# Performance work log

Measured on AMD Instinct MI355X. Metric: run time of the kernel, lower is better.

## Reference

```python
import math
import jax
import jax.numpy as jnp
from jax import lax
import numpy as np

D_MODEL = 1024
BATCH = 4
SEQ = 4096
DEPTH = 2

CTX_LEN = 256
GRID_W = 64
D_MIX = 2 * D_MODEL
W_BR = D_MIX // 4
NORM_EPS = 1e-6

HY_ORDER = 2
HY_EMB = 33
HY_BANDS = (HY_EMB - 1) // 2
HY_HID = 64
HY_SHORT = 3
HY_TARGET = 1e-2
HY_MIN_DECAY = math.log(HY_TARGET) / 1.5
HY_MAX_DECAY = math.log(HY_TARGET) / 0.3
HY_EPS = 1e-6

RG_HEADS = 8
RG_HD = W_BR // RG_HEADS
RG_C = 8.0
RG_CONV = 4

HG_DK = 128
HG_HEADS = W_BR // HG_DK
HG_CHUNK = 64

M2_HD = 64
M2_HEADS = W_BR // M2_HD
M2_GROUPS = 2
M2_STATE = 128
M2_CONV = 4
M2_CHUNK = 64
M2_XBC = W_BR + 2 * M2_GROUPS * M2_STATE

PIECES = (3 * W_BR, W_BR, W_BR, W_BR, W_BR, W_BR, W_BR, W_BR, W_BR, M2_XBC, M2_HEADS, W_BR)
IN_COLS = sum(PIECES)
SPLIT_IDX = tuple(int(v) for v in np.cumsum(PIECES)[:-1])


def rmsnorm(x, w):
    xf = x.astype(jnp.float32)
    y = xf * lax.rsqrt(jnp.mean(xf * xf, axis=-1, keepdims=True) + NORM_EPS)
    return (y * w.astype(jnp.float32)).astype(x.dtype)


def dwconv(x, w, b, pad_lo, pad_hi):
    y = lax.conv_general_dilated(x, w.astype(x.dtype)[:, None, :], window_strides=(1,),
                                 padding=[(pad_lo, pad_hi)],
                                 dimension_numbers=('NWC', 'WIO', 'NWC'),
                                 feature_group_count=x.shape[-1])
    return y + b.astype(x.dtype)


def to_colmajor(a, rows):
    b, n, ch = a.shape
    return a.reshape(b, rows, GRID_W, ch).transpose(0, 2, 1, 3).reshape(b, n, ch)


def from_colmajor(a, rows):
    b, n, ch = a.shape
    return a.reshape(b, GRID_W, rows, ch).transpose(0, 2, 1, 3).reshape(b, n, ch)


def bidir(dir_fn, ctx_fwd, lat_fwd, ctx_bwd, lat_bwd, state0, p_fwd, p_bwd):
    rev = lambda t: tuple(jnp.flip(a, 1) for a in t)
    yc_f, s_f = dir_fn(*ctx_fwd, state0, *p_fwd)
    yl_f, _ = dir_fn(*lat_fwd, s_f, *p_fwd)
    yc_b, s_b = dir_fn(*rev(ctx_bwd), state0, *p_bwd)
    yl_b, _ = dir_fn(*rev(lat_bwd), s_b, *p_bwd)
    return yc_f + jnp.flip(yc_b, 1), yl_f + jnp.flip(yl_b, 1)


def hyena_filters(n, w1, b1, w2, b2, w3, freq):
    f32 = jnp.float32
    t = jnp.linspace(0.0, 1.0, n, dtype=f32)[:, None]
    bands = jnp.linspace(1e-4, HY_BANDS - 1, HY_BANDS, dtype=f32)[None]
    ang = (2.0 * math.pi / n) * jnp.arange(n, dtype=f32)[:, None] * bands
    z = jnp.concatenate([t, jnp.cos(ang), -jnp.sin(ang)], axis=-1)
    fr = freq.astype(f32)
    h = jnp.sin(fr * (z @ w1.astype(f32) + b1.astype(f32)))
    h = jnp.sin(fr * (h @ w2.astype(f32) + b2.astype(f32)))
    h = (h @ w3.astype(f32)).reshape(n, HY_ORDER, 2, W_BR)
    deltas = jnp.abs(jnp.linspace(HY_MIN_DECAY, HY_MAX_DECAY, W_BR, dtype=f32))
    return h * jnp.exp(-t[:, :, None, None] * deltas)


def two_sided_kernel(h_fwd, h_bwd):
    k = jnp.concatenate([h_fwd, jnp.zeros_like(h_fwd[:1]), jnp.flip(h_bwd[1:], 0)], axis=0)
    return k / (jnp.sum(jnp.abs(k), axis=0, keepdims=True) + HY_EPS)


def fft_conv(u, k):
    n = u.shape[1]
    y = jnp.fft.irfft(jnp.fft.rfft(u, n=2 * n, axis=1) * jnp.fft.rfft(k, axis=0), n=2 * n, axis=1)
    return y[:, :n]


def hyena_mix(u, conv_w, conv_b, w1, b1, w2, b2, w3, freq, skip):
    n = u.shape[1]
    u = dwconv(u, conv_w, conv_b, HY_SHORT // 2, HY_SHORT // 2).astype(jnp.float32)
    v, x1, x2 = jnp.split(u, 3, axis=-1)
    h = hyena_filters(n, w1, b1, w2, b2, w3, freq)
    z = v
    for o, xg in enumerate((x1, x2)):
        k = two_sided_kernel(h[:, o, 0], h[:, o, 1])
        z = xg * (fft_conv(z, k) + skip[o].astype(jnp.float32) * z)
    return z


def _lin_combine(e1, e2):
    a1, b1 = e1
    a2, b2 = e2
    return a1 * a2, a2 * b1 + b2


def rglru_dir(x, h0, conv_w, conv_b, wa, ba, wx, bx, lam):
    f32 = jnp.float32
    bn, n, _ = x.shape
    xc = dwconv(x, conv_w, conv_b, RG_CONV - 1, 0).astype(f32)
    xh = xc.reshape(bn, n, RG_HEADS, RG_HD)
    r = jax.nn.sigmoid(jnp.einsum('blhi,hij->blhj', xh, wa.astype(f32)).reshape(bn, n, W_BR) + ba.astype(f32))
    gi = jax.nn.sigmoid(jnp.einsum('blhi,hij->blhj', xh, wx.astype(f32)).reshape(bn, n, W_BR) + bx.astype(f32))
    log_a = -RG_C * r * jax.nn.softplus(-lam.astype(f32))
    a = jnp.exp(log_a)
    b = jnp.sqrt(-jnp.expm1(2.0 * log_a)) * (gi * xc)
    a_cum, h = lax.associative_scan(_lin_combine, (a, b), axis=1)
    h = h + a_cum * h0[:, None]
    return h, h[:, -1]


def gla_chunked(q, k, v, log_f, s0):
    bn, n, nh, _ = q.shape
    dv = v.shape[-1]
    nc = n // HG_CHUNK
    to_chunks = lambda a: a.reshape(bn, nc, HG_CHUNK, nh, a.shape[-1]).transpose(1, 0, 3, 2, 4)
    mask = jnp.tril(jnp.ones((HG_CHUNK, HG_CHUNK), dtype=bool))[:, :, None]

    def step(s, inp):
        qc, kc, vc, lf = inp
        g = jnp.cumsum(lf, axis=2)
        o_inter = jnp.einsum('bhtd,bhde->bhte', qc * jnp.exp(g), s)
        diff = g[:, :, :, None, :] - g[:, :, None, :, :]
        decay = jnp.exp(jnp.where(mask, diff, -jnp.inf))
        att = jnp.einsum('bhtd,bhsd,bhtsd->bhts', qc, kc, decay)
        o = o_inter + jnp.einsum('bhts,bhse->bhte', att, vc)
        g_last = g[:, :, -1]
        s = jnp.exp(g_last)[..., None] * s + jnp.einsum('bhsd,bhse->bhde', kc * jnp.exp(g_last[:, :, None] - g), vc)
        return s, o

    s_last, o = lax.scan(step, s0, (to_chunks(q), to_chunks(k), to_chunks(v), to_chunks(log_f)))
    return o.transpose(1, 0, 3, 2, 4).reshape(bn, n, nh, dv), s_last


def hgrn2_dir(q, f_logit, v, s0, lb):
    f32 = jnp.float32
    bn, n, _ = q.shape
    lb = lb.astype(f32)
    z = f_logit.astype(f32)
    f = lb + (1.0 - lb) * jax.nn.sigmoid(z)
    k = (1.0 - lb) * jax.nn.sigmoid(-z)
    heads = lambda a: a.reshape(bn, n, HG_HEADS, HG_DK)
    return gla_chunked(heads(q.astype(f32) * HG_DK ** -0.5), heads(k), heads(v.astype(f32)),
                       heads(jnp.log(f)), s0)


def segsum(a):
    cs = jnp.cumsum(a, axis=-1)
    t = a.shape[-1]
    mask = jnp.tril(jnp.ones((t, t), dtype=bool))
    return jnp.where(mask, cs[..., :, None] - cs[..., None, :], -jnp.inf)


def ssd_chunked(xdt, adt, bm, cm, h0):
    bn, n, nh, hp = xdt.shape
    nc = n // M2_CHUNK
    X = xdt.reshape(bn, nc, M2_CHUNK, nh, hp)
    Bc = bm.reshape(bn, nc, M2_CHUNK, nh, M2_STATE)
    Cc = cm.reshape(bn, nc, M2_CHUNK, nh, M2_STATE)
    A = adt.reshape(bn, nc, M2_CHUNK, nh).transpose(0, 3, 1, 2)
    A_cum = jnp.cumsum(A, axis=-1)
    y_diag = jnp.einsum('bclhn,bcshn,bhcls,bcshp->bclhp', Cc, Bc, jnp.exp(segsum(A)), X)
    decay_states = jnp.exp(A_cum[..., -1:] - A_cum)
    states = jnp.einsum('bclhn,bhcl,bclhp->bchpn', Bc, decay_states, X)
    states = jnp.concatenate([h0[:, None], states], axis=1)
    chunk_decay = jnp.exp(segsum(jnp.pad(A_cum[..., -1], ((0, 0), (0, 0), (1, 0)))))
    states = jnp.einsum('bhzc,bchpn->bzhpn', chunk_decay, states)
    y_off = jnp.einsum('bclhn,bchpn,bhcl->bclhp', Cc, states[:, :-1], jnp.exp(A_cum))
    return (y_diag + y_off).reshape(bn, n, nh, hp), states[:, -1]


def ssd_dir(xbc, dt_raw, h0, conv_w, conv_b, dt_bias, a_log, d_skip):
    f32 = jnp.float32
    bn, n, _ = xbc.shape
    xbc = jax.nn.silu(dwconv(xbc, conv_w, conv_b, M2_CONV - 1, 0).astype(f32))
    xs, bm, cm = jnp.split(xbc, [W_BR, W_BR + M2_GROUPS * M2_STATE], axis=-1)
    xs = xs.reshape(bn, n, M2_HEADS, M2_HD)
    rep = M2_HEADS // M2_GROUPS
    bm = jnp.repeat(bm.reshape(bn, n, M2_GROUPS, M2_STATE), rep, axis=2)
    cm = jnp.repeat(cm.reshape(bn, n, M2_GROUPS, M2_STATE), rep, axis=2)
    dt = jax.nn.softplus(dt_raw.astype(f32) + dt_bias.astype(f32))
    a = -jnp.exp(a_log.astype(f32))
    y, h_last = ssd_chunked(xs * dt[..., None], dt * a, bm, cm, h0)
    return y + d_skip.astype(f32)[:, None] * xs, h_last


def head_rmsnorm(o, w):
    o = o * lax.rsqrt(jnp.mean(o * o, axis=-1, keepdims=True) + NORM_EPS)
    return o.reshape(o.shape[0], o.shape[1], -1) * w.astype(jnp.float32)


def merge_branches(u, y_hy, y_rg, y_hg, y_m2, hg_norm_w, m2_norm_w, w_out):
    f32 = jnp.float32
    bn, n = u[0].shape[:2]
    gate = lambda g: jax.nn.silu(g.astype(f32))
    b_hy = y_hy * gate(u[1])
    b_rg = y_rg * gate(u[3])
    b_hg = head_rmsnorm(y_hg, hg_norm_w) * gate(u[8])
    m2 = (y_m2.reshape(bn, n, W_BR) * gate(u[11])).reshape(bn, n, M2_GROUPS, W_BR // M2_GROUPS)
    b_m2 = (m2 * lax.rsqrt(jnp.mean(m2 * m2, axis=-1, keepdims=True) + NORM_EPS)).reshape(bn, n, W_BR) * m2_norm_w.astype(f32)
    y = jnp.concatenate([b_hy, b_rg, b_hg, b_m2], axis=-1).astype(u[0].dtype)
    return y @ w_out


def setup_inputs(seed: int = 0) -> dict:
    key = jax.random.key(seed)
    ks = iter(jax.random.split(key, 48))
    f32 = jnp.float32
    nrm = lambda shape, scale: scale * jax.random.normal(next(ks), shape, f32)
    D, W, X, L = D_MODEL, W_BR, M2_XBC, DEPTH
    ac = jax.random.uniform(next(ks), (L, 2, W), f32, 0.9, 0.999)
    a = ac ** (1.0 / RG_C)
    rg_lam = jnp.log(a) - jnp.log1p(-a)
    dt = jnp.exp(jax.random.uniform(next(ks), (L, 2, M2_HEADS), f32, math.log(1e-3), math.log(1e-1)))
    m2_dt_bias = dt + jnp.log(-jnp.expm1(-dt))
    m2_a_log = jnp.log(jax.random.uniform(next(ks), (L, 2, M2_HEADS), f32, 1.0, 16.0))
    return {
        'x': nrm((BATCH, SEQ, D), 1.0),
        'c': nrm((BATCH, D), 1.0),
        'ctx': nrm((BATCH, CTX_LEN, D), 1.0),
        'c_ctx': nrm((D,), 1.0),
        'w_mod': nrm((L, D, 3 * D), 0.5 * D ** -0.5),
        'b_mod': nrm((L, 3 * D), 0.02),
# ... rest of the reference not shown
```

## Files before the change

kernel.hip:

```cpp
#include <hip/hip_runtime.h>
#include <hip/hip_bf16.h>
#include <hip/hip_cooperative_groups.h>
#include <cstdio>
#include <cstdint>
namespace cg = cooperative_groups;

typedef unsigned short u16;
using bf16x8 = __attribute__((ext_vector_type(8))) short;
using f32x16 = __attribute__((ext_vector_type(16))) float;

#define NTOK 17408
#define NLAT 16384
#define UW 4096
#define EPS 1e-6f

#ifndef PROBE_DUP
#define PROBE_DUP 0
#endif
#ifndef EN_HY
#define EN_HY 1
#endif
#ifndef EN_RG
#define EN_RG 1
#endif
// ... 1174 lines not shown
typedef uint4 __attribute__((aligned(4))) uint4_a4;
__device__ __forceinline__ bf16x8 ld_win8(const u16* base, int y, uint32_t sh) {
  const uint32_t* wp = (const uint32_t*)base + (y >> 1);
  uint4 w = *(const uint4_a4*)wp;
  uint32_t w4 = wp[4];
  FragU f;
  f.u[0] = __builtin_amdgcn_alignbit(w.y, w.x, sh);
  f.u[1] = __builtin_amdgcn_alignbit(w.z, w.y, sh);
  f.u[2] = __builtin_amdgcn_alignbit(w.w, w.z, sh);
  f.u[3] = __builtin_amdgcn_alignbit(w4, w.w, sh);
  return f.v;
}

__device__ __forceinline__ void hy_conv3x8(const u16* col, int t8, int n, float w0, float w1, float w2, float bias, float* out) {
  float f[8]; unpack8(*(const uint4*)(col + t8), f);
  float prev = (t8 > 0) ? bf2f(col[t8 - 1]) : 0.f;
  float next = (t8 + 8 < n) ? bf2f(col[t8 + 8]) : 0.f;
#pragma unroll
  for (int j = 0; j < 8; ++j) {
    float a = (j == 0) ? prev : f[j - 1];
    float cnx = (j == 7) ? next : f[j + 1];
    out[j] = bias + w0 * a + w1 * f[j] + w2 * cnx;
  }
}

#define ZB 5128
#define ZJ 80
#define ZI(B, T) ((B) * ZB + ((T) >> 6) * ZJ + ((T) & 63))
__device__ __forceinline__ void hy_task(const P& p, int l, int c, float* sm) {
  int tid = threadIdx.x; asm volatile("" : "+v"(tid)); const int wave = tid >> 6, lane = tid & 63;
  const int r = lane & 31, h = lane >> 5;
  u16* krr = (u16*)sm;
  u16* zs = krr + 8192 + 64;
  float* red = (float*)(zs + 4 * ZB);
  const u16* UT = p.U;
  const float* cwp = p.hy_conv_w + (size_t)l * 3 * 1536;
  const float* cbp = p.hy_conv_b + (size_t)l * 1536;
  for (int o = 0; o < 2; ++o) {
    const u16* K = p.KF + (size_t)(o * 512 + c) * 8192;
    float asum = 0.f;
#pragma unroll
    for (int i = 0; i < 4; ++i) {
      int idx = (tid + 256 * i) * 8;
      uint4 v = *(const uint4*)(K + idx);
      *(uint4*)(krr + idx) = v;
      float f[8]; unpack8(v, f);
#pragma unroll
      for (int j = 0; j < 8; ++j) asum += fabsf(f[j]);
    }
    asum = wave_sum(asum);
    if (lane == 0) red[wave] = asum;
    if (o == 0) {
      const float w0 = cwp[c], w1 = cwp[1536 + c], w2 = cwp[3072 + c], bs = cbp[c];
#pragma unroll 2
      for (int e = tid; e < 2048; e += 256) {
        int b = e >> 9, t8 = (e & 511) * 8;
        float f[8];
        hy_conv3x8(UT + (size_t)c * NTOK + b * 4096, t8, 4096, w0, w1, w2, bs, f);
        *(uint4*)(zs + ZI(b, t8)) = pack8(f);
      }
    }
    __syncthreads();
    const float scale = 1.f / (red[0] + red[1] + red[2] + red[3] + 1e-6f);
    const float skip = p.hy_skip[(l * 2 + o) * 512 + c];
    f32x16 acc[2][2];
#pragma unroll
    for (int a = 0; a < 2; ++a)
#pragma unroll
      for (int b = 0; b < 2; ++b)
#pragma unroll
        for (int q = 0; q < 16; ++q) acc[a][b][q] = 0.f;
    const int I0 = wave * 16;
    const int Il0 = I0 + (r >> 2), Il1 = I0 + 8 + (r >> 2);
    const u16* zb = zs + (r & 3) * ZB + 8 * h;
    const int ybase = 4096 - r + 8 * h + 48;
    bf16x8 F0, F1, F2, F3, F4, F5;
    const uint32_t ysh = (uint32_t)((ybase & 1) * 16);
    {
      const int y0 = ybase - 64 * (I0 - 63);
      F0 = ld_win8(krr, y0, ysh); F1 = ld_win8(krr, y0 - 16, ysh); F2 = ld_win8(krr, y0 - 32, ysh);
      F3 = ld_win8(krr, y0 - 48, ysh); F4 = ld_win8(krr, y0 - 64, ysh); F5 = ld_win8(krr, y0 - 80, ysh);
    }
#pragma unroll 1
    for (int D = I0 - 63; D <= I0 + 15; ++D) {
      bf16x8 B0[4], B1[4];
      {
        int J0 = Il0 - D, J1 = Il1 - D;
        bool ok0 = (unsigned)J0 < 64u, ok1 = (unsigned)J1 < 64u;
        const u16* zp0 = zb + ZJ * J0; const u16* zp1 = zb + ZJ * J1;
#pragma unroll
        for (int ks = 0; ks < 4; ++ks) {
          bf16x8 z0 = {0, 0, 0, 0, 0, 0, 0, 0}, z1 = {0, 0, 0, 0, 0, 0, 0, 0};
          if (ok0) z0 = *(const bf16x8*)(zp0 + 16 * ks);
          if (ok1) z1 = *(const bf16x8*)(zp1 + 16 * ks);
          B0[ks] = z0; B1[ks] = z1;
        }
      }
      acc[0][0] = __builtin_amdgcn_mfma_f32_32x32x16_bf16(F3, B0[0], acc[0][0], 0, 0, 0);
      acc[0][1] = __builtin_amdgcn_mfma_f32_32x32x16_bf16(F3, B1[0], acc[0][1], 0, 0, 0);
      acc[1][0] = __builtin_amdgcn_mfma_f32_32x32x16_bf16(F5, B0[0], acc[1][0], 0, 0, 0);
      acc[1][1] = __builtin_amdgcn_mfma_f32_32x32x16_bf16(F5, B1[0], acc[1][1], 0, 0, 0);
      acc[0][0] = __builtin_amdgcn_mfma_f32_32x32x16_bf16(F2, B0[1], acc[0][0], 0, 0, 0);
      acc[0][1] = __builtin_amdgcn_mfma_f32_32x32x16_bf16(F2, B1[1], acc[0][1], 0, 0, 0);
      acc[1][0] = __builtin_amdgcn_mfma_f32_32x32x16_bf16(F4, B0[1], acc[1][0], 0, 0, 0);
      acc[1][1] = __builtin_amdgcn_mfma_f32_32x32x16_bf16(F4, B1[1], acc[1][1], 0, 0, 0);
      acc[0][0] = __builtin_amdgcn_mfma_f32_32x32x16_bf16(F1, B0[2], acc[0][0], 0, 0, 0);
      acc[0][1] = __builtin_amdgcn_mfma_f32_32x32x16_bf16(F1, B1[2], acc[0][1], 0, 0, 0);
      acc[1][0] = __builtin_amdgcn_mfma_f32_32x32x16_bf16(F3, B0[2], acc[1][0], 0, 0, 0);
      acc[1][1] = __builtin_amdgcn_mfma_f32_32x32x16_bf16(F3, B1[2], acc[1][1], 0, 0, 0);
      acc[0][0] = __builtin_amdgcn_mfma_f32_32x32x16_bf16(F0, B0[3], acc[0][0], 0, 0, 0);
      acc[0][1] = __builtin_amdgcn_mfma_f32_32x32x16_bf16(F0, B1[3], acc[0][1], 0, 0, 0);
      acc[1][0] = __builtin_amdgcn_mfma_f32_32x32x16_bf16(F2, B0[3], acc[1][0], 0, 0, 0);
      acc[1][1] = __builtin_amdgcn_mfma_f32_32x32x16_bf16(F2, B1[3], acc[1][1], 0, 0, 0);
      F0 = F4; F1 = F5;
      if (D < I0 + 15) {
        const int y1 = ybase - 64 * (D + 1);
        F2 = ld_win8(krr, y1 - 32, ysh); F3 = ld_win8(krr, y1 - 48, ysh);
        F4 = ld_win8(krr, y1 - 64, ysh); F5 = ld_win8(krr, y1 - 80, ysh);
      }
    }
    __syncthreads();
#pragma unroll
    for (int ni = 0; ni < 2; ++ni) {
      u16* zc = zs + (r & 3) * ZB + ZJ * (ni ? Il1 : Il0);
#pragma unroll
      for (int mi = 0; mi < 2; ++mi)
#pragma unroll
        for (int q = 0; q < 16; ++q) {
          int i = 32 * mi + (q & 3) + 8 * (q >> 2) + 4 * h;
          float zo = bf2f(zc[i]);
          zc[i] = f2bf(scale * acc[mi][ni][q] + skip * zo);
        }
    }
    __syncthreads();
    {
      const int ch = (o + 1) * 512 + c;
      const float w0 = cwp[ch], w1 = cwp[1536 + ch], w2 = cwp[3072 + ch], bs = cbp[ch];
#pragma unroll 2
      for (int e = tid; e < 2048; e += 256) {
        int b = e >> 9, t8 = (e & 511) * 8;
        float xg[8], y[8];
        hy_conv3x8(UT + (size_t)ch * NTOK + b * 4096, t8, 4096, w0, w1, w2, bs, xg);
        unpack8(*(const uint4*)(zs + ZI(b, t8)), y);
#pragma unroll
        for (int j = 0; j < 8; ++j) y[j] *= xg[j];
        if (o == 0) *(uint4*)(zs + ZI(b, t8)) = pack8(y);
        else {
          float gf[8]; unpack8(*(const uint4*)(UT + (size_t)(1536 + c) * NTOK + b * 4096 + t8), gf);
#pragma unroll
          for (int j = 0; j < 8; ++j) y[j] *= gf[j];
          *(uint4*)(p.U + (size_t)c * NTOK + b * 4096 + t8) = pack8(y);
        }
      }
    }
    __syncthreads();
  }
  if (l == 0) {
    const int t = tid;
    for (int o = 0; o < 2; ++o) {
      const u16* K = p.KFC + (size_t)(o * 512 + c) * 512;
      float asum = 0.f;
      {
        uint32_t w2 = *(const uint32_t*)(K + tid * 2);
        *(uint32_t*)(krr + tid * 2) = w2;
        asum = fabsf(bflo(w2)) + fabsf(bfhi(w2));
      }
      asum = wave_sum(asum);
      if (lane == 0) red[wave] = asum;
      if (o == 0) {
        const float w0 = cwp[c], w1 = cwp[1536 + c], w2 = cwp[3072 + c], bs = cbp[c];
        if (tid < 128) {
          int b = tid >> 5, t8 = (tid & 31) * 8;
          float f[8];
          hy_conv3x8(UT + (size_t)c * NTOK + NLAT + b * 256, t8, 256, w0, w1, w2, bs, f);
          *(uint4*)(zs + ZI(b, t8)) = pack8(f);
        }
      }
      __syncthreads();
      const float scale = 1.f / (red[0] + red[1] + red[2] + red[3] + 1e-6f);
      float a0 = 0, a1 = 0, a2 = 0, a3 = 0;
      for (int s2 = 0; s2 < 256; ++s2) {
        float kv = bf2f(krr[256 - t + s2]);
        a0 += kv * bf2f(zs[ZI(0, s2)]); a1 += kv * bf2f(zs[ZI(1, s2)]); a2 += kv * bf2f(zs[ZI(2, s2)]); a3 += kv * bf2f(zs[ZI(3, s2)]);
      }
      const float skip = p.hy_skip[(l * 2 + o) * 512 + c];
      float y[4];
      y[0] = scale * a0 + skip * bf2f(zs[ZI(0, t)]); y[1] = scale * a1 + skip * bf2f(zs[ZI(1, t)]);
      y[2] = scale * a2 + skip * bf2f(zs[ZI(2, t)]); y[3] = scale * a3 + skip * bf2f(zs[ZI(3, t)]);
      __syncthreads();
      {
        const int ch = (o + 1) * 512 + c;
        const float w0 = cwp[ch], w1 = cwp[1536 + ch], w2 = cwp[3072 + ch], bs = cbp[ch];
#pragma unroll
        for (int b = 0; b < 4; ++b) {
          const u16* col = UT + (size_t)ch * NTOK + NLAT + b * 256;
          float xg = bs + w1 * bf2f(col[t]);
          if (t > 0) xg += w0 * bf2f(col[t - 1]);
          if (t < 255) xg += w2 * bf2f(col[t + 1]);
          float zn = xg * y[b];
          if (o == 0) zs[ZI(b, t)] = f2bf(zn);
          else {
            size_t R = (size_t)NLAT + b * 256 + t;
            float gate = bf2f(UT[(size_t)(1536 + c) * NTOK + R]);
            p.U[(size_t)c * NTOK + R] = f2bf(zn * gate);
          }
        }
      }
      __syncthreads();
    }
  }
}

__device__ __forceinline__ void fin_rows(const P& p, int l, int chunk) {
  int tid = threadIdx.x; asm volatile("" : "+v"(tid)); const int wave = tid >> 6, lane = tid & 63;
  for (int rr = 0; rr < 16; ++rr) {
    int R = chunk * 64 + wave * 16 + rr;
    {
      uint4* yp = (uint4*)(p.Y2 + (size_t)R * 1024 + lane * 8);
      float o[8]; unpack8(*yp, o);
      float ss = 0;
#pragma unroll
      for (int j = 0; j < 8; ++j) ss += o[j] * o[j];
      ss += __shfl_xor(ss, 1); ss += __shfl_xor(ss, 2); ss += __shfl_xor(ss, 4); ss += __shfl_xor(ss, 8);
      float rinv = rsqrtf(ss * (1.f / 128.f) + EPS);
      float gf[8]; unpack8(*(const uint4*)(p.U + (size_t)NTOK * 2048 + (size_t)R * 2048 + 1024 + lane * 8), gf);
#pragma unroll
      for (int j = 0; j < 8; ++j) o[j] = o[j] * rinv * p.hg_norm_w[l * 512 + lane * 8 + j] * gf[j];
      *yp = pack8(o);
    }
    {
      uint4* yp = (uint4*)(p.Y2 + (size_t)R * 1024 + 512 + lane * 8);
      float o[8]; unpack8(*yp, o);
      float gf[8]; unpack8(*(const uint4*)(p.U + (size_t)NTOK * 2048 + (size_t)R * 2048 + 1536 + lane * 8), gf);
      float ss = 0;
#pragma unroll
      for (int j = 0; j < 8; ++j) { o[j] *= gf[j]; ss += o[j] * o[j]; }
      ss += __shfl_xor(ss, 1); ss += __shfl_xor(ss, 2); ss += __shfl_xor(ss, 4); ss += __shfl_xor(ss, 8); ss += __shfl_xor(ss, 16);
      float rinv = rsqrtf(ss * (1.f / 256.f) + EPS);
#pragma unroll
      for (int j = 0; j < 8; ++j) o[j] = o[j] * rinv * p.m2_norm_w[l * 512 + lane * 8 + j];
      *yp = pack8(o);
    }
  }
}

__device__ __forceinline__ void ph_mixB(const P& p, int l, int bid, int nb, float* sm) {
  for (int t = bid; t < 512 + 512; t += nb) {
    if (t < 512) { if (EN_RG) rg_task<0>(p, l, t, sm); }
    else { if (EN_HY) hy_task(p, l, t - 512, sm); }
    __syncthreads();
  }
}
__device__ __forceinline__ void hy_transpose(const P& p, int tile, u16* sm) {
  int tid = threadIdx.x; asm volatile("" : "+v"(tid));
  const int ct = tile & 7, rt = tile >> 3;
  const int c0 = ct * 64, R0 = rt * 64;
#pragma unroll
  for (int i = 0; i < 2; ++i) {
    int q = tid + 256 * i; int cc = q >> 3, seg = q & 7;
    *(uint4*)(sm + cc * 72 + seg * 8) = *(const uint4*)(p.U + (size_t)(c0 + cc) * NTOK + R0 + seg * 8);
  }
  __syncthreads();
#pragma unroll
  for (int i = 0; i < 2; ++i) {
    int q = tid + 256 * i; int rr = q >> 3, seg = q & 7;
    FragU f;
#pragma unroll
    for (int j = 0; j < 4; ++j)
      f.u[j] = (uint32_t)sm[(seg * 8 + 2 * j) * 72 + rr] | ((uint32_t)sm[(seg * 8 + 2 * j + 1) * 72 + rr] << 16);
    *(uint4*)(p.HL + (size_t)(R0 + rr) * 1024 + c0 + seg * 8) = f.q;
  }
}
__device__ __forceinline__ void ph_mixB2(const P& p, int l, int bid, int nb, float* sm) {
  const int nfin = (l == 0 ? NTOK : NLAT) / 64;
  const int ntr = nfin * 8;
  for (int t = bid; t < 512 + nfin + ntr; t += nb) {
    if (t < 512) { if (EN_RG) rg_task<1>(p, l, t, sm); }
    else if (t < 512 + nfin) fin_rows(p, l, t - 512);
    else hy_transpose(p, t - 512 - nfin, (u16*)sm);
    __syncthreads();
  }
}
__device__ __forceinline__ void ph_final(const P& p, int bid, int nb) {
  int tid = threadIdx.x; asm volatile("" : "+v"(tid)); const int wave = tid >> 6, lane = tid & 63;
  for (int R = bid * 4 + wave; R < NLAT; R += nb * 4) {
    float4* rp = (float4*)(p.out + (size_t)R * 1024);
    float4 v[4]; float ss = 0;
#pragma unroll
    for (int i = 0; i < 4; ++i) {
      v[i] = rp[lane + i * 64];
      ss += v[i].x * v[i].x + v[i].y * v[i].y + v[i].z * v[i].z + v[i].w * v[i].w;
    }
    ss = wave_sum(ss);
    float rinv = rsqrtf(ss * (1.f / 1024.f) + EPS);
#pragma unroll
    for (int i = 0; i < 4; ++i) {
      float4 w = *(const float4*)(p.final_norm_w + (lane + i * 64) * 4);
      float4 o; o.x = v[i].x * rinv * w.x; o.y = v[i].y * rinv * w.y; o.z = v[i].z * rinv * w.z; o.w = v[i].w * rinv * w.w;
      rp[lane + i * 64] = o;
    }
  }
}

__device__ __forceinline__ void gbar(unsigned* cnt, unsigned target) {
  asm volatile("s_waitcnt vmcnt(0)" ::: "memory");
  __syncthreads();
  if (threadIdx.x == 0) {
    __builtin_amdgcn_fence(__ATOMIC_RELEASE, "agent");
    asm volatile("s_waitcnt vmcnt(0)" ::: "memory");
    (void)__hip_atomic_fetch_add(cnt, 1u, __ATOMIC_RELAXED, __HIP_MEMORY_SCOPE_AGENT);
    unsigned sp = 0;
    while (__hip_atomic_load(cnt, __ATOMIC_RELAXED, __HIP_MEMORY_SCOPE_AGENT) < target) {
      __builtin_amdgcn_s_sleep(1);
      if (++sp > (1u << 22)) break;
    }
    __builtin_amdgcn_fence(__ATOMIC_ACQUIRE, "agent");
    asm volatile("s_waitcnt vmcnt(0)" ::: "memory");
  }
  __syncthreads();
}

#define SMEM_BYTES 57600
__global__ void __launch_bounds__(256, 2) mega(P p) {
  __shared__ __align__(16) unsigned char smem[SMEM_BYTES];
  cg::grid_group grid = cg::this_grid();
  const int bid = blockIdx.x, nb = gridDim.x;
  float* smf = (float*)smem; u16* smh = (u16*)smem;
#ifndef PHM
#define PHM 0xffff
#endif
  if (PHM & 1) ph_mod(p, bid, nb, smf);
  grid.sync();
  unsigned nbar = 0;
  for (int l = 0; l < 2; ++l) {
    if (PHM & 2) ph_norm(p, l, bid, nb);
    if (PHM & 4) ph_wconv(p, l, bid, nb, smf, l == 0 ? 0 : 114 * 16, 114 * 16 + 16 * 32);
    gbar(p.BAR, (++nbar) * (unsigned)nb);
    if (PHM & 16) ph_gemm<0>(p, l, bid, nb, smh);
    gbar(p.BAR, (++nbar) * (unsigned)nb);
#if PROBE_DUP == 3
    ph_gemm<0>(p, l, bid, nb, smh);
    gbar(p.BAR, (++nbar) * (unsigned)nb);
#endif
#if PROBE_DUP == 10
    ph_norm(p, l, bid, nb);
    ph_wconv(p, l, bid, nb, smf);
    gbar(p.BAR, (++nbar) * (unsigned)nb);
#endif
    if (PHM & 32) ph_mixA0(p, l, bid, nb, smem);
    gbar(p.BAR, (++nbar) * (unsigned)nb);
    if (PHM & 32) ph_mixA1(p, l, bid, nb, smem);
    gbar(p.BAR, (++nbar) * (unsigned)nb);
#if PROBE_DUP == 8
    ph_mixA0(p, l, bid, nb, smem);
    gbar(p.BAR, (++nbar) * (unsigned)nb);
    ph_mixA1(p, l, bid, nb, smem);
    gbar(p.BAR, (++nbar) * (unsigned)nb);
#endif
    if (PHM & 64) ph_gemm<1>(p, l, bid, nb, smh);
    if (PHM & 8) ph_filt(p, l, bid, nb, smf);
    gbar(p.BAR, (++nbar) * (unsigned)nb);
#if PROBE_DUP == 2
    ph_mixB(p, l, bid, nb, smf);
    gbar(p.BAR, (++nbar) * (unsigned)nb);
#endif
#if PROBE_DUP == 4
    ph_gemm<1>(p, l, bid, nb, smh);
    gbar(p.BAR, (++nbar) * (unsigned)nb);
#endif
#if PROBE_DUP == 9
    ph_gemm<1>(p, l, bid, nb, smh, 1);
    gbar(p.BAR, (++nbar) * (unsigned)nb);
#endif
    if (PHM & 128) ph_mixB(p, l, bid, nb, smf);
    gbar(p.BAR, (++nbar) * (unsigned)nb);
    if (PHM & 128) ph_mixB2(p, l, bid, nb, smf);
    gbar(p.BAR, (++nbar) * (unsigned)nb);
#if PROBE_DUP == 7
    for (int t = bid; t < 512; t += nb) { rg_task<1>(p, l, t, smf); __syncthreads(); }
    gbar(p.BAR, (++nbar) * (unsigned)nb);
#endif
    if (PHM & 256) ph_gemm<2>(p, l, bid, nb, smh);
    if ((PHM & 4) && l == 0) ph_wconv(p, 1, bid, nb, smf, 0, 114 * 16);
    gbar(p.BAR, (++nbar) * (unsigned)nb);
  }
  if (PHM & 512) ph_final(p, bid, nb);
}

extern "C" void kernel_launch(void* const* d_in, const int* in_sizes, int n_in, void* d_out, int out_size,
                              void* d_ws, size_t ws_size, hipStream_t stream) {
  static int grid_blocks = 0;
  if (!grid_blocks) {
    int dev = 0, cus = 0, per_cu = 0;
    hipGetDevice(&dev);
    hipDeviceGetAttribute(&cus, hipDeviceAttributeMultiprocessorCount, dev);
    hipOccupancyMaxActiveBlocksPerMultiprocessor(&per_cu, mega, 256, 0);
    if (per_cu < 1) per_cu = 1;
    if (per_cu > 2) per_cu = 2;
    grid_blocks = cus * per_cu;
  }
  P p{};
  const float** fp = (const float**)&p;
  for (int i = 0; i < 34; ++i) fp[i] = (const float*)d_in[i];
  p.out = (float*)d_out;
  char* w = (char*)d_ws;
  size_t off = 0;
  auto take = [&](size_t bytes) { char* r = w + off; off += (bytes + 255) & ~(size_t)255; return r; };
  p.U = (u16*)take((size_t)NTOK * UW * 2);
  p.HL = (u16*)take((size_t)NTOK * 1024 * 2);
  p.Y2 = (u16*)take((size_t)NTOK * 1024 * 2);
  p.WT = (u16*)take((size_t)7296 * 1024 * 2);
  p.WoT = (u16*)take((size_t)1024 * 2048 * 2);
  p.KF = (u16*)take((size_t)1024 * 8192 * 2);
  p.DT = (float*)take((size_t)NTOK * 8 * 4);
  p.MOD = (float*)take((size_t)2 * 5 * 3072 * 4);
  p.SUM = (float*)take((size_t)4 * 2 * 17 * 512 * 2 * 4);
  {
    char* Z = take((size_t)16777216);
    p.SSH = (float*)Z; p.XC = (float*)(Z + 8388608); p.KFC = (u16*)(Z + 12582912);
  }
  p.PS = (float*)take((size_t)16 * 2 * 8 * 128 * 4);
  p.PA = (float*)take((size_t)16 * 2 * 8 * 4 * 4);
  p.BAR = (unsigned*)take((size_t)256);
  if (off > ws_size) { fprintf(stderr, "workspace too small: need %zu have %zu\n", off, ws_size); return; }
  (void)hipMemsetAsync(p.BAR, 0, 256, stream);
  void* args[] = {&p};
  hipError_t e = hipLaunchCooperativeKernel((void*)mega, dim3(grid_blocks), dim3(256), args, 0, stream);
  if (e != hipSuccess) fprintf(stderr, "cooperative launch failed: %s (grid %d)\n", hipGetErrorString(e), grid_blocks);
}
```

Before: 3.456 ms.

## Replace flat global barrier with hierarchical per-XCD barrier

Swaps the single global atomic-counter grid barrier for a two-level barrier. Blocks first arrive on a per-XCD counter, and only the last arriver of each XCD touches a top-level counter. Waiters then spin on a per-XCD generation word. The aim is to cut cross-die atomic contention and polling traffic across roughly 16 barriers per run. It adds a startup discovery pass that counts blocks per XCD, plus timeout logic, and it depends on reading the XCC id register correctly.

```diff
diff --git a/kernel.hip b/kernel.hip
--- a/kernel.hip
+++ b/kernel.hip
@@ -1500,6 +1500,76 @@
   }
 }
 
+#define XB_TMO      128
+#define XB_XCNT(j)  (256  + 64 * (j))
+#define XB_XSUB(j)  (1280 + 64 * (j))
+#define XB_XGEN(j)  (2304 + 64 * (j))
+#define XB_TOP      3328
+#define XB_TOPGEN   3392
+#define XCD_BAR_WORDS 3456
+#define XB_SPIN_CAP (1u << 18)
+#define LAS __attribute__((address_space(3)))
+
+__device__ __forceinline__ unsigned xb_ld(unsigned* p)              { return __hip_atomic_load(p, __ATOMIC_RELAXED, __HIP_MEMORY_SCOPE_AGENT); }
+__device__ __forceinline__ unsigned xb_add(unsigned* p, unsigned v) { return __hip_atomic_fetch_add(p, v, __ATOMIC_RELAXED, __HIP_MEMORY_SCOPE_AGENT); }
+__device__ __forceinline__ unsigned xb_xcc_id() { return (unsigned)__builtin_amdgcn_s_getreg((3 << 11) | 20) & 0xFu; }
+#define XB_SPIN(cond, bar) do { unsigned _sp = 0; while (cond) { __builtin_amdgcn_s_sleep(1); \
+    if ((++_sp & 255u) == 0u) { if (xb_ld(&(bar)[XB_TMO])) break; if (_sp > XB_SPIN_CAP) { atomicAdd(&(bar)[XB_TMO], 1u); break; } } } } while (0)
+
+struct XcdBarrier {
+    unsigned* bar; unsigned x;
+    volatile LAS unsigned* st;
+};
+
+__device__ __forceinline__ XcdBarrier xcd_barrier_post(unsigned* bar, volatile LAS unsigned* st) {
+    XcdBarrier b; b.bar = bar; b.x = xb_xcc_id(); b.st = st;
+    if (threadIdx.x == 0) (void)xb_add(&bar[XB_XCNT(b.x)], 1u);
+    return b;
+}
+__device__ __forceinline__ void xcd_barrier_complete(unsigned* bar, unsigned x, unsigned& nloc, unsigned& nx) {
+    const unsigned G = gridDim.x * gridDim.y * gridDim.z;
+    unsigned sum, cnt, mine, sp = 0u;
+    for (;;) {
+        sum = 0u; cnt = 0u; mine = 0u;
+#pragma unroll
+        for (unsigned j = 0; j < 16; ++j) { const unsigned c = xb_ld(&bar[XB_XCNT(j)]); sum += c; cnt += (c > 0u) ? 1u : 0u; mine = (j == x) ? c : mine; }
+        if (sum == G) break;
+        __builtin_amdgcn_s_sleep(1);
+        if ((++sp & 255u) == 0u) { if (xb_ld(&bar[XB_TMO])) break; if (sp > XB_SPIN_CAP) { atomicAdd(&bar[XB_TMO], 1u); break; } }
+    }
+    nloc = mine > 0u ? mine : 1u; nx = cnt > 0u ? cnt : 1u;
+}
+
+__device__ __forceinline__ void xcd_barrier(const XcdBarrier& b) {
+    asm volatile("s_waitcnt vmcnt(0)" ::: "memory");
+    __syncthreads();
+    if (threadIdx.x == 0) {
+        unsigned* bar = b.bar;
+        __builtin_amdgcn_s_waitcnt(0);
+        unsigned nloc = b.st[0], nx = b.st[1];
+        if (nloc == 0u) { xcd_barrier_complete(bar, b.x, nloc, nx); b.st[0] = nloc; b.st[1] = nx; }
+        const unsigned old = xb_add(&bar[XB_XSUB(b.x)], 1u);
+        const unsigned gen = old / nloc;
+        if (old + 1u == (gen + 1u) * nloc) {
+            __builtin_amdgcn_fence(__ATOMIC_RELEASE, "agent");
+            asm volatile("s_waitcnt vmcnt(0)" ::: "memory");
+            const unsigned og = xb_add(&bar[XB_TOP], 1u);
+            const unsigned tg = og / nx;
+            if (og + 1u == (tg + 1u) * nx) xb_add(&bar[XB_TOPGEN], 1u);
+            else XB_SPIN(xb_ld(&bar[XB_TOPGEN]) == tg, bar);
+            __builtin_amdgcn_fence(__ATOMIC_ACQUIRE, "agent");
+            xb_add(&bar[XB_XGEN(b.x)], 1u);
+            asm volatile("s_waitcnt vmcnt(0)" ::: "memory");
+        } else {
+            XB_SPIN(xb_ld(&bar[XB_XGEN(b.x)]) == gen, bar);
+            __builtin_amdgcn_fence(__ATOMIC_ACQUIRE, "agent");
+            asm volatile("s_waitcnt vmcnt(0)" ::: "memory");
+        }
+    }
+    __syncthreads();
+}
+
+
 __device__ __forceinline__ void gbar(unsigned* cnt, unsigned target) {
   asm volatile("s_waitcnt vmcnt(0)" ::: "memory");
   __syncthreads();
@@ -1522,6 +1592,10 @@
 __global__ void __launch_bounds__(256, 2) mega(P p) {
   __shared__ __align__(16) unsigned char smem[SMEM_BYTES];
   cg::grid_group grid = cg::this_grid();
+  __shared__ uint4 xb_words;
+  if (threadIdx.x == 0) xb_words = make_uint4(0u, 0u, 0u, 0u);
+  __syncthreads();
+  XcdBarrier xbar = xcd_barrier_post(p.BAR, (volatile LAS unsigned*)&xb_words);
   const int bid = blockIdx.x, nb = gridDim.x;
   float* smf = (float*)smem; u16* smh = (u16*)smem;
 #ifndef PHM
@@ -1533,54 +1607,54 @@
   for (int l = 0; l < 2; ++l) {
     if (PHM & 2) ph_norm(p, l, bid, nb);
     if (PHM & 4) ph_wconv(p, l, bid, nb, smf, l == 0 ? 0 : 114 * 16, 114 * 16 + 16 * 32);
-    gbar(p.BAR, (++nbar) * (unsigned)nb);
+    xcd_barrier(xbar);
     if (PHM & 16) ph_gemm<0>(p, l, bid, nb, smh);
-    gbar(p.BAR, (++nbar) * (unsigned)nb);
+    xcd_barrier(xbar);
 #if PROBE_DUP == 3
     ph_gemm<0>(p, l, bid, nb, smh);
-    gbar(p.BAR, (++nbar) * (unsigned)nb);
+    xcd_barrier(xbar);
 #endif
 #if PROBE_DUP == 10
     ph_norm(p, l, bid, nb);
     ph_wconv(p, l, bid, nb, smf);
-    gbar(p.BAR, (++nbar) * (unsigned)nb);
+    xcd_barrier(xbar);
 #endif
     if (PHM & 32) ph_mixA0(p, l, bid, nb, smem);
-    gbar(p.BAR, (++nbar) * (unsigned)nb);
+    xcd_barrier(xbar);
     if (PHM & 32) ph_mixA1(p, l, bid, nb, smem);
-    gbar(p.BAR, (++nbar) * (unsigned)nb);
+    xcd_barrier(xbar);
 #if PROBE_DUP == 8
     ph_mixA0(p, l, bid, nb, smem);
-    gbar(p.BAR, (++nbar) * (unsigned)nb);
+    xcd_barrier(xbar);
     ph_mixA1(p, l, bid, nb, smem);
-    gbar(p.BAR, (++nbar) * (unsigned)nb);
+    xcd_barrier(xbar);
 #endif
     if (PHM & 64) ph_gemm<1>(p, l, bid, nb, smh);
     if (PHM & 8) ph_filt(p, l, bid, nb, smf);
-    gbar(p.BAR, (++nbar) * (unsigned)nb);
+    xcd_barrier(xbar);
 #if PROBE_DUP == 2
     ph_mixB(p, l, bid, nb, smf);
-    gbar(p.BAR, (++nbar) * (unsigned)nb);
+    xcd_barrier(xbar);
 #endif
 #if PROBE_DUP == 4
     ph_gemm<1>(p, l, bid, nb, smh);
-    gbar(p.BAR, (++nbar) * (unsigned)nb);
+    xcd_barrier(xbar);
 #endif
 #if PROBE_DUP == 9
     ph_gemm<1>(p, l, bid, nb, smh, 1);
-    gbar(p.BAR, (++nbar) * (unsigned)nb);
+    xcd_barrier(xbar);
 #endif
     if (PHM & 128) ph_mixB(p, l, bid, nb, smf);
-    gbar(p.BAR, (++nbar) * (unsigned)nb);
+    xcd_barrier(xbar);
     if (PHM & 128) ph_mixB2(p, l, bid, nb, smf);
-    gbar(p.BAR, (++nbar) * (unsigned)nb);
+    xcd_barrier(xbar);
 #if PROBE_DUP == 7
     for (int t = bid; t < 512; t += nb) { rg_task<1>(p, l, t, smf); __syncthreads(); }
-    gbar(p.BAR, (++nbar) * (unsigned)nb);
+    xcd_barrier(xbar);
 #endif
     if (PHM & 256) ph_gemm<2>(p, l, bid, nb, smh);
     if ((PHM & 4) && l == 0) ph_wconv(p, 1, bid, nb, smf, 0, 114 * 16);
-    gbar(p.BAR, (++nbar) * (unsigned)nb);
+    xcd_barrier(xbar);
   }
   if (PHM & 512) ph_final(p, bid, nb);
 }
@@ -1619,9 +1693,9 @@
   }
   p.PS = (float*)take((size_t)16 * 2 * 8 * 128 * 4);
   p.PA = (float*)take((size_t)16 * 2 * 8 * 4 * 4);
-  p.BAR = (unsigned*)take((size_t)256);
+  p.BAR = (unsigned*)take((size_t)XCD_BAR_WORDS * 4);
   if (off > ws_size) { fprintf(stderr, "workspace too small: need %zu have %zu\n", off, ws_size); return; }
-  (void)hipMemsetAsync(p.BAR, 0, 256, stream);
+  (void)hipMemsetAsync(p.BAR, 0, (size_t)XCD_BAR_WORDS * 4, stream);
   void* args[] = {&p};
   hipError_t e = hipLaunchCooperativeKernel((void*)mega, dim3(grid_blocks), dim3(256), args, 0, stream);
   if (e != hipSuccess) fprintf(stderr, "cooperative launch failed: %s (grid %d)\n", hipGetErrorString(e), grid_blocks);
```

After: 2.992 ms (median of 2 runs). 1.15x faster.
